# Kernel optimization log

Hardware: AMD Instinct MI355X
Metric: run time of the kernel (lower is better)

The kernel has to match this reference:

```python
import math
import jax, jax.numpy as jnp
from jax import lax
import numpy as np

D_MODEL = 1024
BATCH = 2
SEQ = 8192
DEPTH = 1

SSD_EXPAND = 2
D_INNER = SSD_EXPAND * D_MODEL
SSD_HEAD_DIM = 64
SSD_HEADS = D_INNER // SSD_HEAD_DIM
SSD_GROUPS = 4
D_STATE = 128
CONV_WIDTH = 4
SSD_CHUNK = 128
D_XBC = D_INNER + 2 * SSD_GROUPS * D_STATE
DIFF_HEADS = 8
DIFF_HEAD_DIM = 64
DIFF_V_DIM = 2 * DIFF_HEAD_DIM
DIFF_QK = DIFF_HEADS * 2 * DIFF_HEAD_DIM
DIFF_V = DIFF_HEADS * DIFF_V_DIM
Q_BLOCK = 128
MEM_LEN = 256
MEM_HEADS = 4
MEM_HEAD_DIM = D_MODEL // MEM_HEADS
PEER_HEADS = 8
PEER_N_KEYS = 128
PEER_N_EXPERTS = PEER_N_KEYS * PEER_N_KEYS
PEER_D_KEY = 256
PEER_HALF = PEER_D_KEY // 2
PEER_TOPK = 16
PEER_BLOCK = 128
ALPHA = (2 * DEPTH) ** 0.25
BETA = (8 * DEPTH) ** -0.25
LN_EPS = 1e-5
RMS_EPS = 1e-5
D_IN_PROJ = D_INNER + D_XBC + SSD_HEADS + 2 * DIFF_QK + DIFF_V + 2 * D_MODEL


def _split_cols(h):
    sizes = (D_INNER, D_XBC, SSD_HEADS, DIFF_QK, DIFF_QK, DIFF_V, D_MODEL, D_MODEL)
    offs = np.cumsum(sizes)[:-1].tolist()
    return jnp.split(h, offs, axis=-1)


def layer_norm(x, g, b):
    xf = x.astype(jnp.float32)
    mu = jnp.mean(xf, axis=-1, keepdims=True)
    var = jnp.mean(jnp.square(xf - mu), axis=-1, keepdims=True)
    return ((xf - mu) * lax.rsqrt(var + LN_EPS) * g + b).astype(x.dtype)


def rms_norm(x, w):
    xf = x.astype(jnp.float32)
    xf = xf * lax.rsqrt(jnp.mean(jnp.square(xf), axis=-1, keepdims=True) + RMS_EPS)
    return (xf * w).astype(x.dtype)


def causal_dwconv(x, w, b):
    y = lax.conv_general_dilated(
        x, w[:, None, :], window_strides=(1,), padding=[(CONV_WIDTH - 1, 0)],
        dimension_numbers=("NWC", "WIO", "NWC"), feature_group_count=x.shape[-1])
    return y + b


def ssd_chunked(X, dtA, Bm, Cm):
    b, l, h, p = X.shape
    g, n = Bm.shape[2], Bm.shape[3]
    e = h // g
    c = l // SSD_CHUNK
    L = SSD_CHUNK
    X = X.reshape(b, c, L, g, e, p)
    A = dtA.astype(jnp.float32).reshape(b, c, L, g, e)
    Bm = Bm.reshape(b, c, L, g, n)
    Cm = Cm.reshape(b, c, L, g, n)
    Acs = jnp.cumsum(A, axis=2)
    AcsT = jnp.moveaxis(Acs, 2, -1)
    seg = AcsT[..., :, None] - AcsT[..., None, :]
    tril = jnp.tril(jnp.ones((L, L), dtype=bool))
    decay = jnp.exp(jnp.where(tril, seg, -jnp.inf))
    CB = jnp.einsum("bclgn,bcsgn->bcgls", Cm, Bm)
    M = CB[:, :, :, None] * decay
    y_diag = jnp.einsum("bcgels,bcsgep->bclgep", M, X)
    decay_states = jnp.exp(Acs[:, :, -1:] - Acs)
    states = jnp.einsum("bclgn,bclgep->bcgepn", Bm, X * decay_states[..., None])
    chunk_decay = jnp.exp(Acs[:, :, -1])

    def step(h_prev, inp):
        st, dec = inp
        return h_prev * dec[..., None, None] + st, h_prev

    h0 = jnp.zeros_like(states[:, 0])
    _, prev = lax.scan(step, h0, (jnp.moveaxis(states, 1, 0), jnp.moveaxis(chunk_decay, 1, 0)))
    prev = jnp.moveaxis(prev, 0, 1)
    y_off = jnp.einsum("bclgn,bcgepn->bclgep", Cm, prev) * jnp.exp(Acs)[..., None]
    return (y_diag + y_off).reshape(b, l, h, p)


def mamba2_branch(z, xbc, dt_raw, conv_w, conv_b, dt_bias, a_log, d_skip, norm_w):
    bsz, seq, _ = z.shape
    xbc = jax.nn.silu(causal_dwconv(xbc, conv_w, conv_b))
    xs, bm, cm = jnp.split(xbc, [D_INNER, D_INNER + SSD_GROUPS * D_STATE], axis=-1)
    dt = jax.nn.softplus(dt_raw.astype(jnp.float32) + dt_bias.astype(jnp.float32))
    a = -jnp.exp(a_log.astype(jnp.float32))
    xh = xs.reshape(bsz, seq, SSD_HEADS, SSD_HEAD_DIM)
    y = ssd_chunked(xh * dt[..., None], dt * a,
                    bm.reshape(bsz, seq, SSD_GROUPS, D_STATE),
                    cm.reshape(bsz, seq, SSD_GROUPS, D_STATE))
    y = y + d_skip[:, None] * xh
    y = y.reshape(bsz, seq, D_INNER) * jax.nn.silu(z)
    yg = y.astype(jnp.float32).reshape(bsz, seq, SSD_GROUPS, D_INNER // SSD_GROUPS)
    yg = yg * lax.rsqrt(jnp.mean(jnp.square(yg), axis=-1, keepdims=True) + RMS_EPS)
    return (yg.reshape(bsz, seq, D_INNER) * norm_w).astype(z.dtype)


def diff_attention(q, k, v, lam, lambda_init, subln_w):
    bsz, seq, _ = q.shape
    nb = seq // Q_BLOCK
    qb = q.reshape(bsz, nb, Q_BLOCK, DIFF_HEADS, 2, DIFF_HEAD_DIM).transpose(1, 0, 3, 4, 2, 5)
    qb = qb * (DIFF_HEAD_DIM ** -0.5)
    kt = k.reshape(bsz, seq, DIFF_HEADS, 2, DIFF_HEAD_DIM).transpose(0, 2, 3, 1, 4)
    vt = v.reshape(bsz, seq, DIFF_HEADS, DIFF_V_DIM).transpose(0, 2, 1, 3)
    key_pos = jnp.arange(seq)

    def one_block(args):
        qblk, blk = args
        s = jnp.einsum("bhmqd,bhmkd->bhmqk", qblk, kt).astype(jnp.float32)
        q_pos = blk * Q_BLOCK + jnp.arange(Q_BLOCK)
        s = jnp.where(key_pos[None, :] <= q_pos[:, None], s, -jnp.inf)
        p = jax.nn.softmax(s, axis=-1)
        att = p[:, :, 0] - lam * p[:, :, 1]
        return jnp.einsum("bhqk,bhkv->bhqv", att.astype(vt.dtype), vt)

    o = lax.map(one_block, (qb, jnp.arange(nb)))
    o = o.transpose(1, 0, 3, 2, 4).reshape(bsz, seq, DIFF_HEADS, DIFF_V_DIM)
    o = rms_norm(o, subln_w) * (1.0 - lambda_init)
    return o.reshape(bsz, seq, DIFF_V)


def memory_cross_attention(x, mem, wq, wk, wv, wo):
    bsz, seq, _ = x.shape
    m = mem.shape[1]
    q = (x @ wq).reshape(bsz, seq, MEM_HEADS, MEM_HEAD_DIM)
    k = (mem @ wk).reshape(bsz, m, MEM_HEADS, MEM_HEAD_DIM)
    v = (mem @ wv).reshape(bsz, m, MEM_HEADS, MEM_HEAD_DIM)
    s = jnp.einsum("bshd,bmhd->bhsm", q, k).astype(jnp.float32) * (MEM_HEAD_DIM ** -0.5)
    p = jax.nn.softmax(s, axis=-1).astype(x.dtype)
    o = jnp.einsum("bhsm,bmhd->bshd", p, v).reshape(bsz, seq, D_MODEL)
    return o @ wo


def peer_ffn(x, wq, sub_keys, peer_u, peer_v):
    bsz, seq, _ = x.shape
    q = (x @ wq).reshape(bsz, seq, PEER_HEADS, 2, PEER_HALF)
    s = jnp.einsum("bshtd,htkd->bshtk", q, sub_keys).astype(jnp.float32)
    top_s, top_i = lax.top_k(s, PEER_TOPK)
    cand_s = (top_s[..., 0, :, None] + top_s[..., 1, None, :]).reshape(bsz, seq, PEER_HEADS, PEER_TOPK * PEER_TOPK)
    cand_i = (top_i[..., 0, :, None] * PEER_N_KEYS + top_i[..., 1, None, :]).reshape(bsz, seq, PEER_HEADS, PEER_TOPK * PEER_TOPK)
    best_s, best_j = lax.top_k(cand_s, PEER_TOPK)
    idx = jnp.take_along_axis(cand_i, best_j, axis=-1)
    gate = jax.nn.softmax(best_s, axis=-1).astype(x.dtype)
    nb = seq // PEER_BLOCK

    def blockify(t):
        return t.reshape(bsz, nb, PEER_BLOCK, *t.shape[2:]).swapaxes(0, 1)

    def one_block(args):
        xb, ib, gb = args
        u = jnp.take(peer_u, ib, axis=0)
        hid = jnp.einsum("bqhkd,bqd->bqhk", u, xb)
        w = gb * jax.nn.gelu(hid, approximate=False)
        vv = jnp.take(peer_v, ib, axis=0)
        return jnp.einsum("bqhk,bqhkd->bqd", w, vv)

    y = lax.map(one_block, (blockify(x), blockify(idx), blockify(gate)))
    return y.swapaxes(0, 1).reshape(bsz, seq, D_MODEL)


def setup_inputs(seed: int = 0) -> dict:
    key = jax.random.key(seed)
    ks = iter(jax.random.split(key, 40))

    def nrm(shape, std):
        return jax.random.normal(next(ks), shape, jnp.float32) * std

    def near_one(shape):
        return 1.0 + 0.01 * jax.random.normal(next(ks), shape, jnp.float32)

    dt0 = jnp.exp(jax.random.uniform(next(ks), (DEPTH, SSD_HEADS), jnp.float32,
                                     math.log(1e-3), math.log(1e-1)))
    dt_bias = dt0 + jnp.log(-jnp.expm1(-dt0))
    a_log = jnp.log(jax.random.uniform(next(ks), (DEPTH, SSD_HEADS), jnp.float32, 1.0, 16.0))
    return {
        "x": nrm((BATCH, SEQ, D_MODEL), 1.0),
        "mem": nrm((BATCH, MEM_LEN, D_MODEL), 1.0),
        "w_in": nrm((DEPTH, D_MODEL, D_IN_PROJ), D_MODEL ** -0.5),
        "conv_w": nrm((DEPTH, CONV_WIDTH, D_XBC), CONV_WIDTH ** -0.5),
        "conv_b": nrm((DEPTH, D_XBC), 0.01),
        "dt_bias": dt_bias,
        "a_log": a_log,
        "d_skip": near_one((DEPTH, SSD_HEADS)),
        "ssd_norm_w": near_one((DEPTH, D_INNER)),
        "w_ssd_br": nrm((DEPTH, D_INNER, D_MODEL), D_INNER ** -0.5),
        "lam_q": nrm((DEPTH, 2, DIFF_HEAD_DIM), 0.1),
        "lam_k": nrm((DEPTH, 2, DIFF_HEAD_DIM), 0.1),
        "subln_w": near_one((DEPTH, DIFF_V_DIM)),
        "w_diff_br": nrm((DEPTH, DIFF_V, D_MODEL), DIFF_V ** -0.5),
        "gate_bias": nrm((DEPTH, 2, D_MODEL), 0.01),
        "w_o": nrm((DEPTH, D_MODEL, D_MODEL), BETA * D_MODEL ** -0.5),
        "ln1_g": near_one((DEPTH, D_MODEL)),
        "ln1_b": nrm((DEPTH, D_MODEL), 0.01),
        "w_cq": nrm((DEPTH, D_MODEL, D_MODEL), D_MODEL ** -0.5),
        "w_ck": nrm((DEPTH, D_MODEL, D_MODEL), D_MODEL ** -0.5),
        "w_cv": nrm((DEPTH, D_MODEL, D_MODEL), D_MODEL ** -0.5),
        "w_co": nrm((DEPTH, D_MODEL, D_MODEL), BETA * D_MODEL ** -0.5),
        "ln2_g": near_one((DEPTH, D_MODEL)),
        "ln2_b": nrm((DEPTH, D_MODEL), 0.01),
        "w_pq": nrm((DEPTH, D_MODEL, PEER_HEADS * PEER_D_KEY), D_MODEL ** -0.5),
        "sub_keys": nrm((DEPTH, PEER_HEADS, 2, PEER_N_KEYS, PEER_HALF), PEER_HALF ** -0.5),
        "peer_u": nrm((DEPTH, PEER_N_EXPERTS, D_MODEL), D_MODEL ** -0.5),
        "peer_v": nrm((DEPTH, PEER_N_EXPERTS, D_MODEL), BETA * PEER_HEADS ** -0.5),
        "ln3_g": near_one((DEPTH, D_MODEL)),
# ... rest of the reference not shown
```

## Files before the change

### kernel.hip

```cpp
#include <hip/hip_runtime.h>
#include <hip/hip_cooperative_groups.h>
namespace cg = cooperative_groups;
#include <cstdio>
#include <cstdint>
#include <cmath>
#include <type_traits>

typedef unsigned short bf16_t;
typedef float f32x4 __attribute__((ext_vector_type(4)));
typedef unsigned u32x4 __attribute__((ext_vector_type(4)));
typedef unsigned u32x2 __attribute__((ext_vector_type(2)));

constexpr int D = 1024, BATCH = 2, SEQ = 8192, M = BATCH * SEQ;
constexpr int DI = 2048, NH = 32, HP = 64, NG = 4, DS = 128, DXBC = 3072;
constexpr int AH = 8, AD = 64, AV = 128;
constexpr int MEML = 256, MH = 4, MHD = 256;
constexpr int PH = 8, PK = 128, PDK = 256, PHALF = 128, PTOP = 16;
constexpr int NIN = 10272, NINP = 10240;
constexpr float ALPHA = 1.189207115002721f;
constexpr float LOG2E = 1.4426950408889634f;
constexpr float QSCALE = 0.125f * LOG2E;
constexpr float CQSCALE = 0.0625f * LOG2E;
constexpr float LAMBDA_INIT = 0.2f;
constexpr int HC_Z = 0, HC_XBC = 2048, HC_Q = 5120, HC_K = 6144, HC_V = 7168, HC_GS = 8192, HC_GA = 9216, HP_ = NINP;
// ... 24 lines not shown
__device__ __forceinline__ unsigned f2bf(float f) { unsigned u = __builtin_bit_cast(unsigned, f); return (u + 0x7fffu + ((u >> 16) & 1u)) >> 16; }
__device__ __forceinline__ float bf2f(unsigned h) { return __builtin_bit_cast(float, h << 16); }
__device__ __forceinline__ unsigned pk2(float lo, float hi) { return f2bf(lo) | (f2bf(hi) << 16); }
__device__ __forceinline__ float bflo(unsigned w) { return __builtin_bit_cast(float, w << 16); }
__device__ __forceinline__ float bfhi(unsigned w) { return __builtin_bit_cast(float, w & 0xffff0000u); }
__device__ __forceinline__ float sigmoidf_(float v) { return __builtin_amdgcn_rcpf(1.f + __expf(-v)); }
__device__ __forceinline__ float siluf_(float v) { return v * __builtin_amdgcn_rcpf(1.f + __expf(-v)); }
__device__ __forceinline__ float wave_sum(float v) {
#pragma unroll
    for (int o = 1; o < 64; o <<= 1) v += __shfl_xor(v, o);
    return v;
}
__device__ __forceinline__ float wave_max(float v) {
#pragma unroll
    for (int o = 1; o < 64; o <<= 1) v = fmaxf(v, __shfl_xor(v, o));
    return v;
}

__device__ __forceinline__ void store_bf16x8(bf16_t* p, const float (&v)[8]) { u32x4 w; w.x = pk2(v[0], v[1]); w.y = pk2(v[2], v[3]); w.z = pk2(v[4], v[5]); w.w = pk2(v[6], v[7]); *(u32x4*)p = w; }
struct EpiPlain { bf16_t* O; int ldc; float scale;
    __device__ __forceinline__ void operator()(int row, int col0, const float (&v)[8]) const { float o[8];
#pragma unroll
        for (int j = 0; j < 8; ++j) o[j] = v[j] * scale; store_bf16x8(O + (size_t)row * ldc + col0, o); } };
struct EpiInProj { bf16_t* H; const float* gate_bias;
    __device__ __forceinline__ void operator()(int row, int col0, const float (&v)[8]) const { float o[8];
        if (col0 >= HC_GS) { const float* gb = gate_bias + (col0 - HC_GS);
#pragma unroll
            for (int j = 0; j < 8; ++j) o[j] = sigmoidf_(v[j] + gb[j]); }
        else { const float s = (col0 >= HC_Q && col0 < HC_K) ? QSCALE : 1.f;
#pragma unroll
            for (int j = 0; j < 8; ++j) o[j] = v[j] * s; }
        store_bf16x8(H + (size_t)row * HP_ + col0, o); } };
struct EpiGate1 { const bf16_t* H; float* T1;
    __device__ __forceinline__ void operator()(int row, int col0, const float (&v)[8]) const {
        const u32x4 g = *(const u32x4*)(H + (size_t)row * HP_ + HC_GS + col0); const unsigned gw[4] = {g.x, g.y, g.z, g.w};
        float* t = T1 + (size_t)row * D + col0;
#pragma unroll
        for (int j = 0; j < 4; ++j) { t[2 * j] = bflo(gw[j]) * v[2 * j]; t[2 * j + 1] = bfhi(gw[j]) * v[2 * j + 1]; } } };
struct EpiGate2 { bf16_t* H; const float* T1;
    __device__ __forceinline__ void operator()(int row, int col0, const float (&v)[8]) const {
        const u32x4 g = *(const u32x4*)(H + (size_t)row * HP_ + HC_GA + col0); const unsigned gw[4] = {g.x, g.y, g.z, g.w};
        const float* t = T1 + (size_t)row * D + col0; float o[8];
#pragma unroll
        for (int j = 0; j < 4; ++j) { o[2 * j] = t[2 * j] + bflo(gw[j]) * v[2 * j]; o[2 * j + 1] = t[2 * j + 1] + bfhi(gw[j]) * v[2 * j + 1]; }
        store_bf16x8(H + (size_t)row * HP_ + HC_K + col0, o); } };
struct EpiResid { const float* base; float* out; int row_off; int pad_;
    __device__ __forceinline__ void operator()(int row, int col0, const float (&v)[8]) const {
        const size_t o = (size_t)(row + row_off) * D + col0;
#pragma unroll
        for (int j = 0; j < 8; ++j) out[o + j] = ALPHA * base[o + j] + v[j]; } };


namespace pg8 {
#define PG8_LAS __attribute__((address_space(3)))
typedef short bf16x8 __attribute__((ext_vector_type(8)));
constexpr int BM = 256, BK = 64, HALF = 128, HTB = HALF * BK * 2, STAGE_BYTES = 8 * HTB, NXCD = 8, WGM = 8;
__host__ __device__ __forceinline__ int lds_byte(int r, int c) { const int st = (r >> 4) * 2 + (c >> 5), rr = r & 15, cc = c & 31, ob = rr * 64 + cc * 2; return st * 1024 + (ob ^ (((ob >> 9) & 1) << 5)); }
__host__ __device__ __forceinline__ void stage_rc(int b, int& R, int& C) { const int st = b / 1024, sb = b % 1024, swz = sb ^ (((sb >> 9) & 1) << 5); R = (st >> 1) * 16 + swz / 64; C = (st & 1) * 32 + (swz % 64) / 2; }
__host__ __device__ __forceinline__ int perm32(int rho) { const int n = rho >> 4, i = rho & 15; return 8 * (i >> 2) + 4 * n + (i & 3); }
struct Unit { int pm, pn; };
struct Gemm { const bf16_t* A; const bf16_t* Bt; int M, N, K, lda; };
struct StaticOrder {
    int nM, nN, nwg, G, c;
    __host__ __device__ void init(int M, int N, int G_, int c_) { nM = M / BM; nN = N / BM; nwg = nM * nN; G = G_; c = c_; }
    __host__ __device__ bool next(int i, Unit& u) const {
        const long L = (long)i * G + c; if (L >= nwg) return false;
        int wgid = (int)L; { const int q = nwg / NXCD, r = nwg % NXCD, xcd = wgid % NXCD, off = wgid / NXCD; wgid = (xcd < r ? xcd * (q + 1) : r * (q + 1) + (xcd - r) * q) + off; }
        const int nig = WGM * nN, gid = wgid / nig, fm = gid * WGM, gsz = (nM - fm) < WGM ? (nM - fm) : WGM;
// ... 92 lines not shown
    PG8_BAR;
#undef PG8_SA
#undef PG8_SB
#undef PG8_STAGE
#undef PG8_LDA
#undef PG8_LDB
#undef PG8_MMA
#undef PG8_WAIT_V
#undef PG8_WAIT_L
#undef PG8_BAR
#undef PG8_SCHED
}
}
constexpr int LDS_BYTES = 148480;
namespace dattn {
#define DA_LAS __attribute__((address_space(3)))
typedef short bf16x8 __attribute__((ext_vector_type(8)));
typedef short s16x4 __attribute__((ext_vector_type(4)));
typedef float f32x16 __attribute__((ext_vector_type(16)));
constexpr int KP = 272, VP = 320, KBUF = 64 * KP, VBUF = 64 * VP, BUF = KBUF + VBUF, XOFF = 2 * BUF, LDS_NEED = XOFF + 65536;
static_assert(LDS_NEED <= 147456, "attention LDS");
__device__ __forceinline__ unsigned cvtpk(float lo, float hi) { typedef float f2 __attribute__((ext_vector_type(2))); typedef __bf16 b2 __attribute__((ext_vector_type(2))); f2 v = {lo, hi}; b2 b = __builtin_convertvector(v, b2); return __builtin_bit_cast(unsigned, b); }
__device__ __forceinline__ s16x4 vtr(const DA_LAS unsigned char* p) { typedef short v4i16_t __attribute__((ext_vector_type(4))); return __builtin_bit_cast(s16x4, __builtin_amdgcn_ds_read_tr16_b64_v4i16((DA_LAS v4i16_t*)p)); }
template <bool STORE = true> __device__ __forceinline__ void unit(DA_LAS unsigned char* lds, bf16_t* Hb, int h, int qb, const float* __restrict__ subln_w, float lam) {
    const int tid = opaque_tid(), lane = tid & 63, w = __builtin_amdgcn_readfirstlane(tid >> 6), mp = w >> 2, rb = w & 3, c32 = lane & 31, hh = lane >> 5;
    const int qrow = 128 * qb + 32 * rb + c32;
    bf16x8 qf[4];
    { const bf16_t* qp = Hb + (size_t)qrow * HP_ + HC_Q + h * 128 + 64 * mp + 8 * hh;
#pragma unroll
      for (int s = 0; s < 4; ++s) qf[s] = *(const bf16x8*)(qp + 16 * s); }
    const int srow = tid >> 4, sch = tid & 15;
    const bf16_t* kg = Hb + HC_K + h * 128 + sch * 8; const bf16_t* vg = Hb + HC_V + h * 128 + sch * 8;
    const int nt = 2 * qb + 2;
    u32x4 kr[2], vr[2];
#define DA_LOAD(t) do { _Pragma("unroll") for (int j = 0; j < 2; ++j) { const size_t ro = (size_t)(64 * (t) + srow + 32 * j) * HP_; kr[j] = *(const u32x4*)(kg + ro); vr[j] = *(const u32x4*)(vg + ro); } } while (0)
#define DA_WRITE(buf) do { _Pragma("unroll") for (int j = 0; j < 2; ++j) { *(DA_LAS u32x4*)(lds + (buf) * BUF + (srow + 32 * j) * KP + sch * 16) = kr[j]; *(DA_LAS u32x4*)(lds + (buf) * BUF + KBUF + (srow + 32 * j) * VP + sch * 16) = vr[j]; } } while (0)
    DA_LOAD(0); DA_WRITE(0);
    __syncthreads();
    f32x16 oT[4];
#pragma unroll
    for (int i = 0; i < 4; ++i) oT[i] = (f32x16){0.f, 0.f, 0.f, 0.f, 0.f, 0.f, 0.f, 0.f, 0.f, 0.f, 0.f, 0.f, 0.f, 0.f, 0.f, 0.f};
    float lrow = 0.f;
    f32x16 negm = (f32x16){0.f, 0.f, 0.f, 0.f, 0.f, 0.f, 0.f, 0.f, 0.f, 0.f, 0.f, 0.f, 0.f, 0.f, 0.f, 0.f};
    const int koff = c32 * KP + (64 * mp + 8 * hh) * 2;
    const int voff = KBUF + (4 * hh + ((lane & 15) >> 2)) * VP + (16 * ((lane >> 4) & 1) + 4 * (lane & 3)) * 2;
    for (int t = 0; t < nt; ++t) {
        const int cur = t & 1;
// ... 60 lines not shown
        }
        if (t + 1 < nt) DA_WRITE(cur ^ 1);
        __syncthreads();
    }
#undef DA_LOAD
#undef DA_WRITE
    const float inv = 1.f / (lrow + __shfl_xor(lrow, 32));
    DA_LAS float* X = (DA_LAS float*)(lds + XOFF) + rb * 4096 + lane;
    if (mp == 1) {
#pragma unroll
        for (int i = 0; i < 4; ++i)
#pragma unroll
            for (int r = 0; r < 16; ++r) X[(i * 16 + r) * 64] = oT[i][r] * inv;
    }
    __syncthreads();
    if (mp == 0) {
        float ss = 0.f;
#pragma unroll
        for (int i = 0; i < 4; ++i)
#pragma unroll
            for (int r = 0; r < 16; ++r) { const float o = oT[i][r] * inv - lam * X[(i * 16 + r) * 64]; oT[i][r] = o; ss += o * o; }
        ss += __shfl_xor(ss, 32);
        const float rr = rsqrtf(ss * (1.f / 128.f) + 1e-5f) * (1.f - LAMBDA_INIT);
        bf16_t* op = Hb + (size_t)qrow * HP_ + HC_Q + h * 128 + 4 * hh;
#pragma unroll
        for (int i = 0; i < 4; ++i)
#pragma unroll
            for (int g = 0; g < 4; ++g) { const int d0 = 32 * i + 8 * g; const f32x4 sw = *(const f32x4*)(subln_w + d0 + 4 * hh);
                uint2 o; o.x = pk2(oT[i][4 * g] * rr * sw.x, oT[i][4 * g + 1] * rr * sw.y); o.y = pk2(oT[i][4 * g + 2] * rr * sw.z, oT[i][4 * g + 3] * rr * sw.w);
                if (STORE || o.x == 0x12345u) *(uint2*)(op + d0) = o; }
    }
    __syncthreads();
}
}
namespace ssd {
#define SS_LAS __attribute__((address_space(3)))
typedef short bf16x8 __attribute__((ext_vector_type(8)));
typedef short s16x4 __attribute__((ext_vector_type(4)));
typedef float f32x16 __attribute__((ext_vector_type(16)));
constexpr int XP = 192;
constexpr int BPT = 320;
constexpr int CP = 272;
__device__ __forceinline__ s16x4 vtr(const SS_LAS unsigned char* p) { typedef short v4i16_t __attribute__((ext_vector_type(4))); return __builtin_bit_cast(s16x4, __builtin_amdgcn_ds_read_tr16_b64_v4i16((SS_LAS v4i16_t*)p)); }
__device__ __forceinline__ unsigned cvtpk(float lo, float hi) { typedef float f2 __attribute__((ext_vector_type(2))); typedef __bf16 b2 __attribute__((ext_vector_type(2))); f2 v = {lo, hi}; b2 b = __builtin_convertvector(v, b2); return __builtin_bit_cast(unsigned, b); }
__device__ __forceinline__ void acs_tables(SS_LAS float* ACS, SS_LAS float* DTS, const float* __restrict__ DTb, const float* __restrict__ a_log, int c, int g) {
    const int tid_ = opaque_tid(); const int lane = tid_ & 63, e = __builtin_amdgcn_readfirstlane(tid_ >> 6), h = 8 * g + e;
    const float a = -expf(a_log[h]);
// ... 68 lines not shown
        }
        bf16_t* sp = ST + ((size_t)(c * 32 + 8 * g + e) * 64 + 32 * pb + c32) * 128 + 32 * nb + 4 * hh;
#pragma unroll
        for (int q = 0; q < 4; ++q) { uint2 o; o.x = cvtpk(acc[4 * q], acc[4 * q + 1]); o.y = cvtpk(acc[4 * q + 2], acc[4 * q + 3]); *(uint2*)(sp + 8 * q) = o; }
        __syncthreads();
    }
}
__device__ __forceinline__ void scan_phase(bf16_t* __restrict__ ST, const float* __restrict__ CD, int gtid) {
    const int h = gtid >> 12;
    unsigned* p = (unsigned*)ST + gtid;
    float r0 = 0.f, r1 = 0.f;
    for (int c0 = 0; c0 < 64; c0 += 16) {
        unsigned v[16]; float d[16];
#pragma unroll
        for (int i = 0; i < 16; ++i) { v[i] = p[(size_t)(c0 + i) * 131072]; d[i] = CD[(c0 + i) * 32 + h]; }
#pragma unroll
        for (int i = 0; i < 16; ++i) { p[(size_t)(c0 + i) * 131072] = cvtpk(r0, r1); r0 = r0 * d[i] + bflo(v[i]); r1 = r1 * d[i] + bfhi(v[i]); }
    }
}
constexpr int C_CS = 0, C_BS = 128 * CP  , C_X1 = C_BS  , C_CBT = 2 * 128 * CP  , C_X0 = C_CBT + 32768  , C_ACS = C_X0 + 128 * XP  , C_DTS = C_ACS + 4096,
              C_SSQ = C_DTS + 4096, C_END = C_SSQ + 1024;
static_assert(C_END <= 147456 && 128 * XP <= 128 * CP, "ssd phase C LDS");
template <bool STORE = true> __device__ __forceinline__ void phaseC_unit(SS_LAS unsigned char* lds, bf16_t* __restrict__ Hb, const float* __restrict__ DTb, const float* __restrict__ conv_w, const float* __restrict__ conv_b,
                                            const float* __restrict__ a_log, const float* __restrict__ d_skip, const float* __restrict__ norm_w, const bf16_t* __restrict__ ST, int c, int g) {
    const int tid = opaque_tid(), lane = tid & 63, w = __builtin_amdgcn_readfirstlane(tid >> 6), c32 = lane & 31, hh = lane >> 5;
    SS_LAS float* ACS = (SS_LAS float*)(lds + C_ACS); SS_LAS float* DTS = (SS_LAS float*)(lds + C_DTS); SS_LAS float* SSQ = (SS_LAS float*)(lds + C_SSQ);
    acs_tables(ACS, DTS, DTb, a_log, c, g);
    auto stageX = [&](int e, int item, int buf) {
        const int cg = item >> 5, seg = item & 31;
        conv_item<4>(Hb, 128 * c, 4 * seg, g * 512 + e * 64 + cg * 8, conv_w, conv_b, [&](int l, const float (&v)[8]) {
            u32x4 o; o.x = cvtpk(v[0], v[1]); o.y = cvtpk(v[2], v[3]); o.z = cvtpk(v[4], v[5]); o.w = cvtpk(v[6], v[7]);
            *(SS_LAS u32x4*)(lds + (buf ? C_X1 : C_X0) + l * XP + cg * 16) = o; });
    };
    { const int isC = tid >> 8, it = tid & 255, cg = it >> 4, seg = it & 15;
        conv_item<8>(Hb, 128 * c, 8 * seg, 2048 + isC * 512 + g * 128 + cg * 8, conv_w, conv_b, [&](int l, const float (&v)[8]) {
            u32x4 o; o.x = cvtpk(v[0], v[1]); o.y = cvtpk(v[2], v[3]); o.z = cvtpk(v[4], v[5]); o.w = cvtpk(v[6], v[7]);
            *(SS_LAS u32x4*)(lds + (isC ? C_CS : C_BS) + l * CP + cg * 16) = o; }); }
    if (tid < 256) stageX(0, tid, 0);
    __syncthreads();
    for (int i = w; i < 10; i += 8) {
        const int sb = (i < 4) ? 0 : (i < 7) ? 1 : (i < 9) ? 2 : 3, lb = (i < 4) ? i : (i < 7) ? i - 3 : (i < 9) ? i - 5 : 3;
        f32x16 acc = (f32x16){0.f, 0.f, 0.f, 0.f, 0.f, 0.f, 0.f, 0.f, 0.f, 0.f, 0.f, 0.f, 0.f, 0.f, 0.f, 0.f};
        const SS_LAS unsigned char* bp = lds + C_BS + (32 * sb + c32) * CP + 16 * hh, *cp = lds + C_CS + (32 * lb + c32) * CP + 16 * hh;
#pragma unroll
        for (int ks = 0; ks < 8; ++ks) acc = __builtin_amdgcn_mfma_f32_32x32x16_bf16(*(const SS_LAS bf16x8*)(bp + 32 * ks), *(const SS_LAS bf16x8*)(cp + 32 * ks), acc, 0, 0, 0);
        SS_LAS unsigned* o = (SS_LAS unsigned*)(lds + C_CBT) + (sb * 4 + lb) * 512 + lane;
#pragma unroll
// ... 49 lines not shown
#pragma unroll
        for (int q = 0; q < 4; ++q) {
            const u32x2 zz = zcur[q]; const u32x2 xx = *(const SS_LAS u32x2*)(xr + 16 * q);
            const float zv[4] = {bflo(zz.x), bfhi(zz.x), bflo(zz.y), bfhi(zz.y)}, xv[4] = {bflo(xx.x), bfhi(xx.x), bflo(xx.y), bfhi(xx.y)};
            float y[4];
#pragma unroll
            for (int k = 0; k < 4; ++k) { y[k] = (acc[4 * q + k] + dsk * xv[k]) * (zv[k] * __builtin_amdgcn_rcpf(1.f + __expf(-zv[k]))); ssq += y[k] * y[k]; }
            yt[2 * q] = cvtpk(y[0], y[1]); yt[2 * q + 1] = cvtpk(y[2], y[3]);
        }
#define SS_YSET(E) case E: { _Pragma("unroll") for (int q_ = 0; q_ < 8; ++q_) ypk[E][q_] = yt[q_]; } break;
        switch (e) { SS_YSET(0) SS_YSET(1) SS_YSET(2) SS_YSET(3) SS_YSET(4) SS_YSET(5) SS_YSET(6) default: { _Pragma("unroll") for (int q_ = 0; q_ < 8; ++q_) ypk[7][q_] = yt[q_]; } break; }
#undef SS_YSET
#pragma unroll
        for (int ks = 0; ks < 8; ++ks) pcur[ks] = pnext[ks];
#pragma unroll
        for (int q = 0; q < 4; ++q) zcur[q] = znext[q];
        __syncthreads();
    }
#undef SS_PREF
    ssq += __shfl_xor(ssq, 32);
    if (hh == 0) SSQ[pb * 128 + lrow] = ssq;
    __syncthreads();
    const float rstd = rsqrtf((SSQ[lrow] + SSQ[128 + lrow]) * (1.f / 512.f) + 1e-5f);
    bf16_t* op = Hb + (size_t)(128 * c + lrow) * HP_ + HC_Z + g * 512 + 32 * pb + 4 * hh;
    const float* nw = norm_w + g * 512 + 32 * pb + 4 * hh;
#pragma unroll
    for (int e = 0; e < 8; ++e)
#pragma unroll
        for (int q = 0; q < 4; ++q) { const f32x4 n4 = *(const f32x4*)(nw + e * 64 + 8 * q);
            uint2 o; o.x = cvtpk(bflo(ypk[e][2 * q]) * rstd * n4.x, bfhi(ypk[e][2 * q]) * rstd * n4.y); o.y = cvtpk(bflo(ypk[e][2 * q + 1]) * rstd * n4.z, bfhi(ypk[e][2 * q + 1]) * rstd * n4.w);
            if (STORE || o.x == 0x12345u) *(uint2*)(op + e * 64 + 8 * q) = o; }
    __syncthreads();
}
}


namespace psel {
#define PS_LAS __attribute__((address_space(3)))
typedef short bf16x8 __attribute__((ext_vector_type(8)));
typedef float f32x16 __attribute__((ext_vector_type(16)));
__device__ __forceinline__ int ord(float f) { const int b = __builtin_bit_cast(int, f); return b ^ ((b >> 31) & 0x7fffffff); }
__device__ __forceinline__ float unord(int t) { return __builtin_bit_cast(float, t ^ ((t >> 31) & 0x7fffffff)); }
#define PS_INS(top, v) do { int v_ = (v); _Pragma("unroll") for (int i_ = 0; i_ < 16; ++i_) { const int hi_ = max(top[i_], v_); v_ = min(top[i_], v_); top[i_] = hi_; } } while (0)
__device__ __forceinline__ void stage1(PS_LAS int* EXall, const bf16_t* __restrict__ QP, const bf16_t* __restrict__ SUBK, int tok0, int hp) {
    const int tid = opaque_tid(), lane = tid & 63, w1 = __builtin_amdgcn_readfirstlane(tid >> 6), c32 = lane & 31, hh = lane >> 5;
    PS_LAS int* EX = EXall + hp * 4096;
    {
// ... 600 lines not shown
            if (it < I0) sp::transpose_item(w_in, NIN, 0, D, 160, WinT, 0, scr, it, lane);
            else if (it < I1) sp::transpose_item(w_in, NIN, 5152, D, 160, WinT, 5120, scr, it - I0, lane);
            else if (it < I2) sp::transpose_item(PIN(9), D, 0, DI, 32, (bf16_t*)(ws + WS_WSSD), 0, scr, it - I1, lane);
            else if (it < I3) sp::transpose_item(PIN(13), D, 0, D, 32, (bf16_t*)(ws + WS_WDIFF), 0, scr, it - I2, lane);
            else if (it < I4) sp::transpose_item(PIN(15), D, 0, D, 32, (bf16_t*)(ws + WS_WO), 0, scr, it - I3, lane);
            else if (it < I5) sp::transpose_item(PIN(18), D, 0, D, 32, (bf16_t*)(ws + WS_WCQ), 0, scr, it - I4, lane);
            else if (it < I6) sp::transpose_item(PIN(19), D, 0, D, 32, WckvT, 0, scr, it - I5, lane);
            else if (it < I7) sp::transpose_item(PIN(20), D, 0, D, 32, WckvT, 1024, scr, it - I6, lane);
            else if (it < I8) sp::transpose_item(PIN(21), D, 0, D, 32, (bf16_t*)(ws + WS_WCO), 0, scr, it - I7, lane);
            else sp::transpose_item(PIN(24), 2048, 0, D, 64, (bf16_t*)(ws + WS_WPQ), 0, scr, it - I8, lane);
        }
        const float* x = PIN(0);
        sp::cvt_range(PIN(1), (bf16_t*)(ws + WS_MEMB), (size_t)BATCH * MEML * D / 4, gtid, gthreads);
        sp::cvt_range(PIN(25), (bf16_t*)(ws + WS_SUBK), (size_t)PH * 2 * PK * PHALF / 4, gtid, gthreads);
        __syncthreads();
        sp::dt_stage_w((SP_LAS float*)lds, w_in);
        sp::dt_items((SP_LAS float*)lds, (SP_LAS float*)lds + 32768, (SP_LAS float*)lds + 36896  , x, PIN(5), (float*)(ws + WS_DT), (bf16_t*)(ws + WS_XB), c, G, M / 4);
        __syncthreads();
        if (c == 0 && tid == 0) { const float* lam_q = PIN(10); const float* lam_k = PIN(11); float s0 = 0.f, s1 = 0.f;
            for (int i = 0; i < 64; ++i) { s0 += lam_q[i] * lam_k[i]; s1 += lam_q[64 + i] * lam_k[64 + i]; }
            ((float*)(ws + WS_CTL))[CW_LAM] = expf(s0) - expf(s1) + LAMBDA_INIT; }
    }
    GSYNC();
    { PH_BEGIN; unsigned char* ws = PWS;
      run_gemm(lds, (const bf16_t*)(ws + WS_XB), D, (const bf16_t*)(ws + WS_WIN), SEQ, NINP, D, EpiInProj{(bf16_t*)(ws + WS_H), PIN(14)}); }
    GSYNC();
#pragma unroll 1
    for (int b = 0; b < BATCH; ++b) {
        { PH_BEGIN; unsigned char* ws = PWS; const int c = blockIdx.x, G = gridDim.x;
          bf16_t* H = (bf16_t*)(ws + WS_H); const float* DTb = (const float*)(ws + WS_DT) + (size_t)b * SEQ * 32;
          for (int u = c; u < 256; u += G) ssd::phaseA_unit((SS_LAS unsigned char*)lds, H, DTb, PIN(3), PIN(4), PIN(6), (bf16_t*)(ws + WS_T1), (float*)(ws + WS_CTL) + 1024, u >> 2, u & 3);
          const float lam = ((const float*)(ws + WS_CTL))[CW_LAM]; const float* subln_w = PIN(12);
#if PROBE_ATTN
          for (int u = c; u < 256; u += G) { const int h = u >> 5, j = u & 31;
              dattn::unit<false>((DA_LAS unsigned char*)lds, H, h, 63 - j, subln_w, lam);
              dattn::unit<false>((DA_LAS unsigned char*)lds, H, h, j, subln_w, lam); }
#endif
          for (int u = c; u < 256; u += G) { const int h = u >> 5, j = u & 31;
              dattn::unit((DA_LAS unsigned char*)lds, H, h, 63 - j, subln_w, lam);
              dattn::unit((DA_LAS unsigned char*)lds, H, h, j, subln_w, lam); } }
        GSYNC();
        { PH_BEGIN; unsigned char* ws = PWS; const int tid = opaque_tid();
          for (size_t i = (size_t)blockIdx.x * 512 + tid; i < 131072; i += (size_t)gridDim.x * 512) ssd::scan_phase((bf16_t*)(ws + WS_T1), (const float*)(ws + WS_CTL) + 1024, (int)i); }
        GSYNC();
        { PH_BEGIN; unsigned char* ws = PWS; const int c = blockIdx.x, G = gridDim.x;
#if PROBE_SSD
          for (int u = c; u < 256; u += G) ssd::phaseA_unit((SS_LAS unsigned char*)lds, (bf16_t*)(ws + WS_H), (const float*)(ws + WS_DT) + (size_t)b * SEQ * 32, PIN(3), PIN(4), PIN(6), (bf16_t*)(POUT + (size_t)SEQ * D), (float*)(ws + WS_CTL) + 8192, u >> 2, u & 3);
          for (int u = c; u < 256; u += G) ssd::phaseC_unit<false>((SS_LAS unsigned char*)lds, (bf16_t*)(ws + WS_H), (const float*)(ws + WS_DT) + (size_t)b * SEQ * 32, PIN(3), PIN(4), PIN(6), PIN(7), PIN(8), (const bf16_t*)(ws + WS_T1), u >> 2, u & 3);
#endif
          for (int u = c; u < 256; u += G) ssd::phaseC_unit((SS_LAS unsigned char*)lds, (bf16_t*)(ws + WS_H), (const float*)(ws + WS_DT) + (size_t)b * SEQ * 32, PIN(3), PIN(4), PIN(6), PIN(7), PIN(8), (const bf16_t*)(ws + WS_T1), u >> 2, u & 3); }
        GSYNC();
        { PH_BEGIN; unsigned char* ws = PWS; bf16_t* H = (bf16_t*)(ws + WS_H); float* T1 = (float*)(ws + WS_T1);
          run_gemm(lds, H + HC_Z, HP_, (const bf16_t*)(ws + WS_WSSD), SEQ, D, DI, EpiGate1{H, T1});
          run_gemm(lds, H + HC_Q, HP_, (const bf16_t*)(ws + WS_WDIFF), SEQ, D, D, EpiGate2{H, T1});
          if (b == 0) {
              const int hs = (int)gridDim.x / 2;
              run_gemm(lds, (const bf16_t*)(ws + WS_MEMB), D, (const bf16_t*)(ws + WS_WCKV), BATCH * MEML, D, D, EpiPlain{(bf16_t*)(ws + WS_KCVC), D, 1.f}, hs);
              for (int bb = 0; bb < BATCH; ++bb)
                  run_gemm(lds, (const bf16_t*)(ws + WS_WCKV) + (size_t)D * D, D, (const bf16_t*)(ws + WS_MEMB) + (size_t)bb * MEML * D, D, MEML, D, EpiPlain{(bf16_t*)(ws + WS_KCVC) + (size_t)BATCH * MEML * D + (size_t)bb * D * MEML, MEML, 1.f}, hs + 8 + 4 * bb);
          }
          if (b == BATCH - 1 && 2 * (int)blockIdx.x >= (int)gridDim.x) { const int tid = opaque_tid(); const int half = (gridDim.x + 1) / 2;
              const size_t gt = (size_t)(blockIdx.x - half) * 512 + tid, gn = (size_t)(gridDim.x - half) * 512;
              sp::cvt_fp8_range(PIN(26), ws + WS_PU, (size_t)PK * PK * D / 16, sp::PEER_SU, gt, gn);
              sp::cvt_fp8_range(PIN(27), ws + WS_PV, (size_t)PK * PK * D / 16, sp::PEER_SV, gt, gn); } }
        GSYNC();
        { PH_BEGIN; unsigned char* ws = PWS;
          run_gemm(lds, (const bf16_t*)(ws + WS_H) + HC_K, HP_, (const bf16_t*)(ws + WS_WO), SEQ, D, D, EpiResid{PIN(0), POUT, b * SEQ, 0}); }
        GSYNC();
        if (b + 1 < BATCH) {
            { PH_BEGIN; unsigned char* ws = PWS;
              run_gemm(lds, (const bf16_t*)(ws + WS_XB) + (size_t)(b + 1) * SEQ * D, D, (const bf16_t*)(ws + WS_WIN), SEQ, NINP, D, EpiInProj{(bf16_t*)(ws + WS_H), PIN(14)}); }
            GSYNC();
        }
    }
    { PH_BEGIN; unsigned char* ws = PWS; const int tid = opaque_tid(), lane = tid & 63, wave = __builtin_amdgcn_readfirstlane(tid >> 6), c = blockIdx.x, G = gridDim.x;
      float* out = POUT; const float* g = PIN(16); const float* bb = PIN(17); bf16_t* XB = (bf16_t*)(ws + WS_X1B);
      for (int r = c * 8 + wave; r < M; r += G * 8) sp::ln_row(out, g, bb, XB, r, lane); }
    GSYNC();
    { PH_BEGIN; unsigned char* ws = PWS;
      run_gemm(lds, (const bf16_t*)(ws + WS_X1B), D, (const bf16_t*)(ws + WS_WCQ), M, D, D, EpiPlain{(bf16_t*)(ws + WS_QC), D, CQSCALE}); }
    GSYNC();
    { PH_BEGIN; unsigned char* ws = PWS; const int c = blockIdx.x, G = gridDim.x;
      for (int u = c; u < 256; u += G) xattn::unit((XA_LAS unsigned char*)lds, (const bf16_t*)(ws + WS_QC), (const bf16_t*)(ws + WS_KCVC), (const bf16_t*)(ws + WS_KCVC) + (size_t)BATCH * MEML * D, (bf16_t*)(ws + WS_XO), u >> 2, u & 3); }
    GSYNC();
    { PH_BEGIN; unsigned char* ws = PWS; float* out = POUT;
      run_gemm(lds, (const bf16_t*)(ws + WS_XO), D, (const bf16_t*)(ws + WS_WCO), M, D, D, EpiResid{out, out, 0, 0}); }
    GSYNC();
    { PH_BEGIN; unsigned char* ws = PWS; const int tid = opaque_tid(), lane = tid & 63, wave = __builtin_amdgcn_readfirstlane(tid >> 6), c = blockIdx.x, G = gridDim.x;
      float* out = POUT; const float* g = PIN(22); const float* bb = PIN(23); bf16_t* XB = (bf16_t*)(ws + WS_X1B);
      for (int r = c * 8 + wave; r < M; r += G * 8) sp::ln_row(out, g, bb, XB, r, lane); }
    GSYNC();
    { PH_BEGIN; unsigned char* ws = PWS;
      run_gemm(lds, (const bf16_t*)(ws + WS_X1B), D, (const bf16_t*)(ws + WS_WPQ), M, 2048, D, EpiPlain{(bf16_t*)(ws + WS_QP), 2048, 1.f}); }
    GSYNC();
    { PH_BEGIN; unsigned char* ws = PWS; const int c = blockIdx.x, G = gridDim.x;
      for (int t = 64 * c; t < M; t += 64 * G) {
          for (int hp = 0; hp < 4; ++hp) psel::stage1((PS_LAS int*)lds, (const bf16_t*)(ws + WS_QP), (const bf16_t*)(ws + WS_SUBK), t, hp);
          __syncthreads();
          psel::stage2((PS_LAS int*)lds, (int*)(ws + WS_IDX), (float*)(ws + WS_GATE), t);
          __syncthreads(); } }
// ... 35 lines not shown
```

Before: 2.296 ms.

## Batch output GEMMs of both batches into shared phases and fold setup work into LN phase

Batch 0's SSD output, attention output and gate values are sent to side buffers (parts of the output tensor and XB workspace), so the gated branch GEMMs and the W_o residual GEMM for both batches can run together in single phases, each batch on half the grid. This removes two grid-wide syncs per batch and gives larger concurrent GEMM phases. The memory K/V projection and the FP8 conversion of the PEER weights move into the first LayerNorm phase, spread across separate block groups. The gated intermediate T1 changes from fp32 to bf16, which lowers precision slightly, and the side buffers rely on the output region being free until later.

```diff
diff --git a/kernel.hip b/kernel.hip
--- a/kernel.hip
+++ b/kernel.hip
@@ -70,7 +70,7 @@
     __device__ __forceinline__ void operator()(int row, int col0, const float (&v)[8]) const { float o[8];
 #pragma unroll
         for (int j = 0; j < 8; ++j) o[j] = v[j] * scale; store_bf16x8(O + (size_t)row * ldc + col0, o); } };
-struct EpiInProj { bf16_t* H; const float* gate_bias;
+struct EpiInProj { bf16_t* H; const float* gate_bias; bf16_t* GSO;
     __device__ __forceinline__ void operator()(int row, int col0, const float (&v)[8]) const { float o[8];
         if (col0 >= HC_GS) { const float* gb = gate_bias + (col0 - HC_GS);
 #pragma unroll
@@ -78,7 +78,8 @@
         else { const float s = (col0 >= HC_Q && col0 < HC_K) ? QSCALE : 1.f;
 #pragma unroll
             for (int j = 0; j < 8; ++j) o[j] = v[j] * s; }
-        store_bf16x8(H + (size_t)row * HP_ + col0, o); } };
+        if (GSO != nullptr && col0 >= HC_GS && col0 < HC_GA) store_bf16x8(GSO + (size_t)row * D + (col0 - HC_GS), o);
+        else store_bf16x8(H + (size_t)row * HP_ + col0, o); } };
 struct EpiGate1 { const bf16_t* H; float* T1;
     __device__ __forceinline__ void operator()(int row, int col0, const float (&v)[8]) const {
         const u32x4 g = *(const u32x4*)(H + (size_t)row * HP_ + HC_GS + col0); const unsigned gw[4] = {g.x, g.y, g.z, g.w};
@@ -92,6 +93,18 @@
 #pragma unroll
         for (int j = 0; j < 4; ++j) { o[2 * j] = t[2 * j] + bflo(gw[j]) * v[2 * j]; o[2 * j + 1] = t[2 * j + 1] + bfhi(gw[j]) * v[2 * j + 1]; }
         store_bf16x8(H + (size_t)row * HP_ + HC_K + col0, o); } };
+struct EpiGate1g { const bf16_t* GS; bf16_t* T; int ldg; int pad_;
+    __device__ __forceinline__ void operator()(int row, int col0, const float (&v)[8]) const {
+        const u32x4 g = *(const u32x4*)(GS + (size_t)row * ldg + col0); const unsigned gw[4] = {g.x, g.y, g.z, g.w}; float o[8];
+#pragma unroll
+        for (int j = 0; j < 4; ++j) { o[2 * j] = bflo(gw[j]) * v[2 * j]; o[2 * j + 1] = bfhi(gw[j]) * v[2 * j + 1]; }
+        store_bf16x8(T + (size_t)row * D + col0, o); } };
+struct EpiGate2g { const bf16_t* GA; const bf16_t* T; bf16_t* MIX; int ldg; int ldm;
+    __device__ __forceinline__ void operator()(int row, int col0, const float (&v)[8]) const {
+        const u32x4 g = *(const u32x4*)(GA + (size_t)row * ldg + col0), t = *(const u32x4*)(T + (size_t)row * D + col0); const unsigned gw[4] = {g.x, g.y, g.z, g.w}, tw[4] = {t.x, t.y, t.z, t.w}; float o[8];
+#pragma unroll
+        for (int j = 0; j < 4; ++j) { o[2 * j] = bflo(tw[j]) + bflo(gw[j]) * v[2 * j]; o[2 * j + 1] = bfhi(tw[j]) + bfhi(gw[j]) * v[2 * j + 1]; }
+        store_bf16x8(MIX + (size_t)row * ldm + col0, o); } };
 struct EpiResid { const float* base; float* out; int row_off; int pad_;
     __device__ __forceinline__ void operator()(int row, int col0, const float (&v)[8]) const {
         const size_t o = (size_t)(row + row_off) * D + col0;
@@ -230,7 +243,7 @@
 static_assert(LDS_NEED <= 147456, "attention LDS");
 __device__ __forceinline__ unsigned cvtpk(float lo, float hi) { typedef float f2 __attribute__((ext_vector_type(2))); typedef __bf16 b2 __attribute__((ext_vector_type(2))); f2 v = {lo, hi}; b2 b = __builtin_convertvector(v, b2); return __builtin_bit_cast(unsigned, b); }
 __device__ __forceinline__ s16x4 vtr(const DA_LAS unsigned char* p) { typedef short v4i16_t __attribute__((ext_vector_type(4))); return __builtin_bit_cast(s16x4, __builtin_amdgcn_ds_read_tr16_b64_v4i16((DA_LAS v4i16_t*)p)); }
-template <bool STORE = true> __device__ __forceinline__ void unit(DA_LAS unsigned char* lds, bf16_t* Hb, int h, int qb, const float* __restrict__ subln_w, float lam) {
+template <bool STORE = true> __device__ __forceinline__ void unit(DA_LAS unsigned char* lds, bf16_t* Hb, int h, int qb, const float* __restrict__ subln_w, float lam, bf16_t* Ob, int ldo) {
     const int tid = opaque_tid(), lane = tid & 63, w = __builtin_amdgcn_readfirstlane(tid >> 6), mp = w >> 2, rb = w & 3, c32 = lane & 31, hh = lane >> 5;
     const int qrow = 128 * qb + 32 * rb + c32;
     bf16x8 qf[4];
@@ -337,7 +350,7 @@
             for (int r = 0; r < 16; ++r) { const float o = oT[i][r] * inv - lam * X[(i * 16 + r) * 64]; oT[i][r] = o; ss += o * o; }
         ss += __shfl_xor(ss, 32);
         const float rr = rsqrtf(ss * (1.f / 128.f) + 1e-5f) * (1.f - LAMBDA_INIT);
-        bf16_t* op = Hb + (size_t)qrow * HP_ + HC_Q + h * 128 + 4 * hh;
+        bf16_t* op = Ob + (size_t)qrow * ldo + h * 128 + 4 * hh;
 #pragma unroll
         for (int i = 0; i < 4; ++i)
 #pragma unroll
@@ -452,7 +465,7 @@
               C_SSQ = C_DTS + 4096, C_END = C_SSQ + 1024;
 static_assert(C_END <= 147456 && 128 * XP <= 128 * CP, "ssd phase C LDS");
 template <bool STORE = true> __device__ __forceinline__ void phaseC_unit(SS_LAS unsigned char* lds, bf16_t* __restrict__ Hb, const float* __restrict__ DTb, const float* __restrict__ conv_w, const float* __restrict__ conv_b,
-                                            const float* __restrict__ a_log, const float* __restrict__ d_skip, const float* __restrict__ norm_w, const bf16_t* __restrict__ ST, int c, int g) {
+                                            const float* __restrict__ a_log, const float* __restrict__ d_skip, const float* __restrict__ norm_w, const bf16_t* __restrict__ ST, int c, int g, bf16_t* Yb, int ldy) {
     const int tid = opaque_tid(), lane = tid & 63, w = __builtin_amdgcn_readfirstlane(tid >> 6), c32 = lane & 31, hh = lane >> 5;
     SS_LAS float* ACS = (SS_LAS float*)(lds + C_ACS); SS_LAS float* DTS = (SS_LAS float*)(lds + C_DTS); SS_LAS float* SSQ = (SS_LAS float*)(lds + C_SSQ);
     acs_tables(ACS, DTS, DTb, a_log, c, g);
@@ -548,7 +561,7 @@
     if (hh == 0) SSQ[pb * 128 + lrow] = ssq;
     __syncthreads();
     const float rstd = rsqrtf((SSQ[lrow] + SSQ[128 + lrow]) * (1.f / 512.f) + 1e-5f);
-    bf16_t* op = Hb + (size_t)(128 * c + lrow) * HP_ + HC_Z + g * 512 + 32 * pb + 4 * hh;
+    bf16_t* op = Yb + (size_t)(128 * c + lrow) * ldy + g * 512 + 32 * pb + 4 * hh;
     const float* nw = norm_w + g * 512 + 32 * pb + 4 * hh;
 #pragma unroll
     for (int e = 0; e < 8; ++e)
@@ -1195,8 +1208,13 @@
             ((float*)(ws + WS_CTL))[CW_LAM] = expf(s0) - expf(s1) + LAMBDA_INIT; }
     }
     GSYNC();
+#define YS0_  ((bf16_t*)POUT)
+#define AO0_  ((bf16_t*)((unsigned char*)POUT + 32 * MiB))
+#define GS0_  ((bf16_t*)((unsigned char*)POUT + 48 * MiB))
+#define GA0_  ((bf16_t*)(ws + WS_XB))
+#define MIX0_ ((bf16_t*)(ws + WS_XB) + (size_t)SEQ * D)
     { PH_BEGIN; unsigned char* ws = PWS;
-      run_gemm(lds, (const bf16_t*)(ws + WS_XB), D, (const bf16_t*)(ws + WS_WIN), SEQ, NINP, D, EpiInProj{(bf16_t*)(ws + WS_H), PIN(14)}); }
+      run_gemm(lds, (const bf16_t*)(ws + WS_XB), D, (const bf16_t*)(ws + WS_WIN), SEQ, NINP, D, EpiInProj{(bf16_t*)(ws + WS_H), PIN(14), GS0_}); }
     GSYNC();
 #pragma unroll 1
     for (int b = 0; b < BATCH; ++b) {
@@ -1204,51 +1222,52 @@
           bf16_t* H = (bf16_t*)(ws + WS_H); const float* DTb = (const float*)(ws + WS_DT) + (size_t)b * SEQ * 32;
           for (int u = c; u < 256; u += G) ssd::phaseA_unit((SS_LAS unsigned char*)lds, H, DTb, PIN(3), PIN(4), PIN(6), (bf16_t*)(ws + WS_T1), (float*)(ws + WS_CTL) + 1024, u >> 2, u & 3);
           const float lam = ((const float*)(ws + WS_CTL))[CW_LAM]; const float* subln_w = PIN(12);
-#if PROBE_ATTN
+          bf16_t* Ob = (b == 0) ? AO0_ : (H + HC_Q); const int ldo = (b == 0) ? D : HP_;
           for (int u = c; u < 256; u += G) { const int h = u >> 5, j = u & 31;
-              dattn::unit<false>((DA_LAS unsigned char*)lds, H, h, 63 - j, subln_w, lam);
-              dattn::unit<false>((DA_LAS unsigned char*)lds, H, h, j, subln_w, lam); }
-#endif
-          for (int u = c; u < 256; u += G) { const int h = u >> 5, j = u & 31;
-              dattn::unit((DA_LAS unsigned char*)lds, H, h, 63 - j, subln_w, lam);
-              dattn::unit((DA_LAS unsigned char*)lds, H, h, j, subln_w, lam); } }
+              dattn::unit((DA_LAS unsigned char*)lds, H, h, 63 - j, subln_w, lam, Ob, ldo);
+              dattn::unit((DA_LAS unsigned char*)lds, H, h, j, subln_w, lam, Ob, ldo); } }
         GSYNC();
         { PH_BEGIN; unsigned char* ws = PWS; const int tid = opaque_tid();
           for (size_t i = (size_t)blockIdx.x * 512 + tid; i < 131072; i += (size_t)gridDim.x * 512) ssd::scan_phase((bf16_t*)(ws + WS_T1), (const float*)(ws + WS_CTL) + 1024, (int)i); }
         GSYNC();
-        { PH_BEGIN; unsigned char* ws = PWS; const int c = blockIdx.x, G = gridDim.x;
-#if PROBE_SSD
-          for (int u = c; u < 256; u += G) ssd::phaseA_unit((SS_LAS unsigned char*)lds, (bf16_t*)(ws + WS_H), (const float*)(ws + WS_DT) + (size_t)b * SEQ * 32, PIN(3), PIN(4), PIN(6), (bf16_t*)(POUT + (size_t)SEQ * D), (float*)(ws + WS_CTL) + 8192, u >> 2, u & 3);
-          for (int u = c; u < 256; u += G) ssd::phaseC_unit<false>((SS_LAS unsigned char*)lds, (bf16_t*)(ws + WS_H), (const float*)(ws + WS_DT) + (size_t)b * SEQ * 32, PIN(3), PIN(4), PIN(6), PIN(7), PIN(8), (const bf16_t*)(ws + WS_T1), u >> 2, u & 3);
-#endif
-          for (int u = c; u < 256; u += G) ssd::phaseC_unit((SS_LAS unsigned char*)lds, (bf16_t*)(ws + WS_H), (const float*)(ws + WS_DT) + (size_t)b * SEQ * 32, PIN(3), PIN(4), PIN(6), PIN(7), PIN(8), (const bf16_t*)(ws + WS_T1), u >> 2, u & 3); }
-        GSYNC();
-        { PH_BEGIN; unsigned char* ws = PWS; bf16_t* H = (bf16_t*)(ws + WS_H); float* T1 = (float*)(ws + WS_T1);
-          run_gemm(lds, H + HC_Z, HP_, (const bf16_t*)(ws + WS_WSSD), SEQ, D, DI, EpiGate1{H, T1});
-          run_gemm(lds, H + HC_Q, HP_, (const bf16_t*)(ws + WS_WDIFF), SEQ, D, D, EpiGate2{H, T1});
-          if (b == 0) {
-              const int hs = (int)gridDim.x / 2;
-              run_gemm(lds, (const bf16_t*)(ws + WS_MEMB), D, (const bf16_t*)(ws + WS_WCKV), BATCH * MEML, D, D, EpiPlain{(bf16_t*)(ws + WS_KCVC), D, 1.f}, hs);
-              for (int bb = 0; bb < BATCH; ++bb)
-                  run_gemm(lds, (const bf16_t*)(ws + WS_WCKV) + (size_t)D * D, D, (const bf16_t*)(ws + WS_MEMB) + (size_t)bb * MEML * D, D, MEML, D, EpiPlain{(bf16_t*)(ws + WS_KCVC) + (size_t)BATCH * MEML * D + (size_t)bb * D * MEML, MEML, 1.f}, hs + 8 + 4 * bb);
-          }
-          if (b == BATCH - 1 && 2 * (int)blockIdx.x >= (int)gridDim.x) { const int tid = opaque_tid(); const int half = (gridDim.x + 1) / 2;
-              const size_t gt = (size_t)(blockIdx.x - half) * 512 + tid, gn = (size_t)(gridDim.x - half) * 512;
-              sp::cvt_fp8_range(PIN(26), ws + WS_PU, (size_t)PK * PK * D / 16, sp::PEER_SU, gt, gn);
-              sp::cvt_fp8_range(PIN(27), ws + WS_PV, (size_t)PK * PK * D / 16, sp::PEER_SV, gt, gn); } }
-        GSYNC();
-        { PH_BEGIN; unsigned char* ws = PWS;
-          run_gemm(lds, (const bf16_t*)(ws + WS_H) + HC_K, HP_, (const bf16_t*)(ws + WS_WO), SEQ, D, D, EpiResid{PIN(0), POUT, b * SEQ, 0}); }
+        { PH_BEGIN; unsigned char* ws = PWS; const int c = blockIdx.x, G = gridDim.x; bf16_t* H = (bf16_t*)(ws + WS_H);
+          bf16_t* Yb = (b == 0) ? YS0_ : (H + HC_Z); const int ldy = (b == 0) ? DI : HP_;
+          for (int u = c; u < 256; u += G) ssd::phaseC_unit((SS_LAS unsigned char*)lds, H, (const float*)(ws + WS_DT) + (size_t)b * SEQ * 32, PIN(3), PIN(4), PIN(6), PIN(7), PIN(8), (const bf16_t*)(ws + WS_T1), u >> 2, u & 3, Yb, ldy);
+          if (b == 0) { const int tid = opaque_tid(); bf16_t* ga = GA0_;
+              for (int r0 = 32 * c; r0 < SEQ; r0 += 32 * G) { const int row = r0 + (tid >> 4);
+#pragma unroll
+                  for (int i = 0; i < 8; ++i) { const int ch = (tid & 15) + 16 * i; *(u32x4*)(ga + (size_t)row * D + ch * 8) = *(const u32x4*)(H + (size_t)row * HP_ + HC_GA + ch * 8); } } } }
         GSYNC();
         if (b + 1 < BATCH) {
             { PH_BEGIN; unsigned char* ws = PWS;
-              run_gemm(lds, (const bf16_t*)(ws + WS_XB) + (size_t)(b + 1) * SEQ * D, D, (const bf16_t*)(ws + WS_WIN), SEQ, NINP, D, EpiInProj{(bf16_t*)(ws + WS_H), PIN(14)}); }
+              run_gemm(lds, (const bf16_t*)(ws + WS_XB) + (size_t)(b + 1) * SEQ * D, D, (const bf16_t*)(ws + WS_WIN), SEQ, NINP, D, EpiInProj{(bf16_t*)(ws + WS_H), PIN(14), nullptr}); }
             GSYNC();
         }
     }
+    { PH_BEGIN; unsigned char* ws = PWS; bf16_t* H = (bf16_t*)(ws + WS_H); bf16_t* T1a = (bf16_t*)(ws + WS_T1); bf16_t* T1b = T1a + (size_t)SEQ * D; const int hs = (int)gridDim.x / 2;
+      run_gemm(lds, H + HC_Z, HP_, (const bf16_t*)(ws + WS_WSSD), SEQ, D, DI, EpiGate1g{H + HC_GS, T1b, HP_, 0}, 0);
+      run_gemm(lds, YS0_, DI, (const bf16_t*)(ws + WS_WSSD), SEQ, D, DI, EpiGate1g{GS0_, T1a, D, 0}, hs);
+      run_gemm(lds, H + HC_Q, HP_, (const bf16_t*)(ws + WS_WDIFF), SEQ, D, D, EpiGate2g{H + HC_GA, T1b, H + HC_K, HP_, HP_}, 0);
+      run_gemm(lds, AO0_, D, (const bf16_t*)(ws + WS_WDIFF), SEQ, D, D, EpiGate2g{GA0_, T1a, MIX0_, D, D}, hs); }
+    GSYNC();
+    { PH_BEGIN; unsigned char* ws = PWS; const int hs = (int)gridDim.x / 2;
+      run_gemm(lds, (const bf16_t*)(ws + WS_H) + HC_K, HP_, (const bf16_t*)(ws + WS_WO), SEQ, D, D, EpiResid{PIN(0), POUT, SEQ, 0}, 0);
+      run_gemm(lds, MIX0_, D, (const bf16_t*)(ws + WS_WO), SEQ, D, D, EpiResid{PIN(0), POUT, 0, 0}, hs); }
+    GSYNC();
     { PH_BEGIN; unsigned char* ws = PWS; const int tid = opaque_tid(), lane = tid & 63, wave = __builtin_amdgcn_readfirstlane(tid >> 6), c = blockIdx.x, G = gridDim.x;
-      float* out = POUT; const float* g = PIN(16); const float* bb = PIN(17); bf16_t* XB = (bf16_t*)(ws + WS_X1B);
-      for (int r = c * 8 + wave; r < M; r += G * 8) sp::ln_row(out, g, bb, XB, r, lane); }
+      const int nk = (G > 32) ? 16 : 0;
+      if (c < nk || nk == 0) {
+          run_gemm(lds, (const bf16_t*)(ws + WS_MEMB), D, (const bf16_t*)(ws + WS_WCKV), BATCH * MEML, D, D, EpiPlain{(bf16_t*)(ws + WS_KCVC), D, 1.f}, 0);
+          for (int bb = 0; bb < BATCH; ++bb)
+              run_gemm(lds, (const bf16_t*)(ws + WS_WCKV) + (size_t)D * D, D, (const bf16_t*)(ws + WS_MEMB) + (size_t)bb * MEML * D, D, MEML, D, EpiPlain{(bf16_t*)(ws + WS_KCVC) + (size_t)BATCH * MEML * D + (size_t)bb * D * MEML, MEML, 1.f}, (nk ? 8 + 4 * bb : 0));
+      }
+      if (c >= nk) {
+          const int cr = c - nk, Gr = G - nk; const size_t gtid = (size_t)cr * 512 + tid, gthreads = (size_t)Gr * 512;
+          float* out = POUT; const float* g = PIN(16); const float* bb = PIN(17); bf16_t* XB = (bf16_t*)(ws + WS_X1B);
+          for (int r = cr * 8 + wave; r < M; r += Gr * 8) sp::ln_row(out, g, bb, XB, r, lane);
+          sp::cvt_fp8_range(PIN(26), ws + WS_PU, (size_t)PK * PK * D / 16, sp::PEER_SU, gtid, gthreads);
+          sp::cvt_fp8_range(PIN(27), ws + WS_PV, (size_t)PK * PK * D / 16, sp::PEER_SV, gtid, gthreads);
+      } }
     GSYNC();
     { PH_BEGIN; unsigned char* ws = PWS;
       run_gemm(lds, (const bf16_t*)(ws + WS_X1B), D, (const bf16_t*)(ws + WS_WCQ), M, D, D, EpiPlain{(bf16_t*)(ws + WS_QC), D, CQSCALE}); }
```

Measured after the change: 2.199 ms. 1.04x faster.
